# Kernel tuning notes

Measured on AMD Instinct MI355X. Metric: run time of the kernel, lower is better.

Reference implementation:

```python
"""Hybrid bidirectional encoder trunk: interleaved chunked gMLP spatial-gating mixer and banded
windowed grouped-query attention with per-head sink logits and a shared T5 relative-position bias.
Each layer is followed by a gated MLP with a centred depthwise convolution over positions.

Inputs:
  x_prompt (BATCH, SEQ, D_MODEL), x_sample (DEC_BATCH, DEC_SEQ, D_MODEL), plus weights.
Outputs:
  (y_prompt (BATCH, SEQ, D_MODEL), y_sample (DEC_BATCH, DEC_SEQ, D_MODEL)), both produced by the
  same DEPTH layers with the same parameter arrays.
"""
import jax, jax.numpy as jnp
from jax import lax
import numpy as np

D_MODEL = 2048
BATCH = 2
SEQ = 8192
DEPTH = 4
DEC_BATCH = 2
DEC_SEQ = 4096

N_MIXERS = 2
N_A_LAYERS = (DEPTH + 1) // 2
N_B_LAYERS = DEPTH // 2
CHUNK = 128
A_WIDTH = D_MODEL
A_GROUPS = 8
A_GROUP_DIM = A_WIDTH // A_GROUPS
HEAD_DIM = 128
N_HEADS = D_MODEL // HEAD_DIM
N_KV_HEADS = 4
Q_PER_KV = N_HEADS // N_KV_HEADS
WINDOW = 128
BLOCK = 128
N_BUCKETS = 32
MAX_DISTANCE = 128
D_FF = ((8 * D_MODEL // 3) + 255) // 256 * 256
CONV_WIDTH = 3
EPS = 1e-6


def rmsnorm(x, g):
    xf = x.astype(jnp.float32)
    y = xf * lax.rsqrt(jnp.mean(xf * xf, axis=-1, keepdims=True) + EPS)
    return (y * g.astype(jnp.float32)).astype(x.dtype)


def _relative_bucket(rel):
    """T5 bidirectional bucket of (key_pos - query_pos); static integer array."""
    half = N_BUCKETS // 2
    max_exact = half // 2
    ret = (rel > 0).astype(np.int32) * half
    n = np.abs(rel)
    nf = np.maximum(n, 1).astype(np.float32)
    large = max_exact + (np.log(nf / max_exact) / np.log(MAX_DISTANCE / max_exact)
                         * (half - max_exact)).astype(np.int32)
    large = np.minimum(large, half - 1)
    return (ret + np.where(n < max_exact, n, large)).astype(np.int32)


def _band_bucket_mask(n_blocks, seq_len):
    """bucket (BLOCK, 3*BLOCK) and validity mask (n_blocks, BLOCK, 3*BLOCK) for banded blocks."""
    a = np.arange(BLOCK)[:, None]
    c = np.arange(3 * BLOCK)[None, :]
    rel = c - BLOCK - a
    bucket = _relative_bucket(rel)
    in_window = np.abs(rel) <= WINDOW
    key_pos = np.arange(n_blocks)[:, None, None] * BLOCK + (c - BLOCK)[None]
    mask = (key_pos >= 0) & (key_pos < seq_len) & in_window[None]
    return bucket, mask


def mixer_a(h, w_in, b_in, v_norm, w_s, b_s, w_out):
    """Chunked gMLP spatial gating: u * (W_s v + b) per channel group within 128-token chunks."""
    B, S, _ = h.shape
    nc = S // CHUNK
    z = jax.nn.gelu(h @ w_in + b_in)
    u, v = jnp.split(z, 2, axis=-1)
    v = rmsnorm(v, v_norm).reshape(B, nc, CHUNK, A_GROUPS, A_GROUP_DIM)
    s = jnp.einsum('gpq,bnqgc->bnpgc', w_s, v) + b_s.T[None, None, :, :, None]
    y = u * s.reshape(B, S, A_WIDTH)
    return y @ w_out


def mixer_b(h, rel_bias, w_qkv, sink, w_out):
    """Windowed GQA (|i-j| <= WINDOW) in banded 128-blocks, T5 relative bias, per-head sink."""
    B, S, _ = h.shape
    nb = S // BLOCK
    qkv = h @ w_qkv
    q, k, v = jnp.split(qkv, [N_HEADS * HEAD_DIM, (N_HEADS + N_KV_HEADS) * HEAD_DIM], axis=-1)
    q = q.reshape(B, nb, BLOCK, N_KV_HEADS, Q_PER_KV, HEAD_DIM)

    def windows(t):
        t = t.reshape(B, S, N_KV_HEADS, HEAD_DIM)
        tp = jnp.pad(t, ((0, 0), (BLOCK, BLOCK), (0, 0), (0, 0)))
        tp = tp.reshape(B, nb + 2, BLOCK, N_KV_HEADS, HEAD_DIM)
        return jnp.concatenate([tp[:, :-2], tp[:, 1:-1], tp[:, 2:]], axis=2)

    kw, vw = windows(k), windows(v)
    bucket, mask = _band_bucket_mask(nb, S)
    bias = rel_bias.astype(jnp.float32)[bucket]
    bias = bias.transpose(2, 0, 1).reshape(N_KV_HEADS, Q_PER_KV, BLOCK, 3 * BLOCK)
    logits = jnp.einsum('bnqkgd,bnckd->bnkgqc', q, kw,
                        preferred_element_type=jnp.float32) * (HEAD_DIM ** -0.5) + bias
    logits = jnp.where(mask[None, :, None, None], logits, -jnp.inf)
    sink_l = sink.astype(jnp.float32).reshape(N_KV_HEADS, Q_PER_KV, 1, 1)
    m = jnp.maximum(jnp.max(logits, axis=-1, keepdims=True), sink_l)
    p = jnp.exp(logits - m)
    denom = jnp.sum(p, axis=-1, keepdims=True) + jnp.exp(sink_l - m)
    p = (p / denom).astype(vw.dtype)
    o = jnp.einsum('bnkgqc,bnckd->bnqkgd', p, vw).reshape(B, S, N_HEADS * HEAD_DIM)
    return o @ w_out


def conv_ffn(h, w_in, conv_w, conv_b, w_out):
    """Gated MLP with centred depthwise conv (width 3) between up-projection and activation."""
    z = h @ w_in
    zp = jnp.pad(z, ((0, 0), (1, 1), (0, 0)))
    z = zp[:, :-2] * conv_w[0] + zp[:, 1:-1] * conv_w[1] + zp[:, 2:] * conv_w[2] + conv_b
    g, u = jnp.split(z, 2, axis=-1)
    return (jax.nn.silu(g) * u) @ w_out


def trunk(x, rel_bias, mix_norm, ffn_norm, final_norm,
          a_w_in, a_b_in, a_v_norm, a_w_s, a_b_s, a_w_out,
          b_w_qkv, b_sink, b_w_out,
          f_w_in, f_conv_w, f_conv_b, f_w_out):
    for i in range(DEPTH):
        h = rmsnorm(x, mix_norm[i])
        j = i // N_MIXERS
        if i % N_MIXERS == 0:
            x = x + mixer_a(h, a_w_in[j], a_b_in[j], a_v_norm[j], a_w_s[j], a_b_s[j], a_w_out[j])
        else:
            x = x + mixer_b(h, rel_bias, b_w_qkv[j], b_sink[j], b_w_out[j])
        h = rmsnorm(x, ffn_norm[i])
        x = x + conv_ffn(h, f_w_in[i], f_conv_w[i], f_conv_b[i], f_w_out[i])
    return rmsnorm(x, final_norm)


def setup_inputs(seed: int = 0) -> dict:
    key = jax.random.key(seed)
    ks = jax.random.split(key, 20)
    f32 = jnp.float32

    def nrm(k, shape, scale):
        return jax.random.normal(k, shape, f32) * scale

    qkv_dim = (N_HEADS + 2 * N_KV_HEADS) * HEAD_DIM
    return {
        "x_prompt": nrm(ks[0], (BATCH, SEQ, D_MODEL), 1.0),
        "x_sample": nrm(ks[1], (DEC_BATCH, DEC_SEQ, D_MODEL), 1.0),
        "rel_bias": nrm(ks[2], (N_BUCKETS, N_HEADS), 0.5),
        "mix_norm": 1.0 + nrm(ks[3], (DEPTH, D_MODEL), 0.02),
        "ffn_norm": 1.0 + nrm(ks[4], (DEPTH, D_MODEL), 0.02),
        "final_norm": 1.0 + nrm(ks[5], (D_MODEL,), 0.02),
        "a_w_in": nrm(ks[6], (N_A_LAYERS, D_MODEL, 2 * A_WIDTH), D_MODEL ** -0.5),
        "a_b_in": nrm(ks[7], (N_A_LAYERS, 2 * A_WIDTH), 0.02),
        "a_v_norm": 1.0 + nrm(ks[8], (N_A_LAYERS, A_WIDTH), 0.02),
        "a_w_s": nrm(ks[9], (N_A_LAYERS, A_GROUPS, CHUNK, CHUNK), CHUNK ** -0.5),
        "a_b_s": 1.0 + nrm(ks[10], (N_A_LAYERS, A_GROUPS, CHUNK), 0.02),
        "a_w_out": nrm(ks[11], (N_A_LAYERS, A_WIDTH, D_MODEL), A_WIDTH ** -0.5),
        "b_w_qkv": nrm(ks[12], (N_B_LAYERS, D_MODEL, qkv_dim), D_MODEL ** -0.5),
        "b_sink": nrm(ks[13], (N_B_LAYERS, N_HEADS), 0.5),
        "b_w_out": nrm(ks[14], (N_B_LAYERS, N_HEADS * HEAD_DIM, D_MODEL), (N_HEADS * HEAD_DIM) ** -0.5),
        "f_w_in": nrm(ks[15], (DEPTH, D_MODEL, 2 * D_FF), D_MODEL ** -0.5),
        "f_conv_w": nrm(ks[16], (DEPTH, CONV_WIDTH, 2 * D_FF), CONV_WIDTH ** -0.5),
        "f_conv_b": nrm(ks[17], (DEPTH, 2 * D_FF), 0.02),
        "f_w_out": nrm(ks[18], (DEPTH, D_FF, D_MODEL), D_FF ** -0.5),
    }


def reference(x_prompt, x_sample, rel_bias, mix_norm, ffn_norm, final_norm,
              a_w_in, a_b_in, a_v_norm, a_w_s, a_b_s, a_w_out,
              b_w_qkv, b_sink, b_w_out,
              f_w_in, f_conv_w, f_conv_b, f_w_out):
    y_prompt = trunk(x_prompt, rel_bias, mix_norm, ffn_norm, final_norm,
                     a_w_in, a_b_in, a_v_norm, a_w_s, a_b_s, a_w_out,
                     b_w_qkv, b_sink, b_w_out,
                     f_w_in, f_conv_w, f_conv_b, f_w_out)
    y_sample = trunk(x_sample, rel_bias, mix_norm, ffn_norm, final_norm,
                     a_w_in, a_b_in, a_v_norm, a_w_s, a_b_s, a_w_out,
                     b_w_qkv, b_sink, b_w_out,
                     f_w_in, f_conv_w, f_conv_b, f_w_out)
    return (y_prompt, y_sample)
```

## Files before the change

### kernel.hip

```cpp
#include <hip/hip_runtime.h>
#include <hip/hip_cooperative_groups.h>
#include <cstdio>
#include <cstdint>
namespace cg = cooperative_groups;
#ifndef MK_COOP
#define MK_COOP 1
#endif
namespace pg8 {
#define PG8_LAS __attribute__((address_space(3)))
typedef unsigned short bf16_t;
typedef short bf16x8 __attribute__((ext_vector_type(8)));
typedef float f32x4 __attribute__((ext_vector_type(4)));
typedef unsigned u32x4 __attribute__((ext_vector_type(4)));
constexpr int BM = 256, BK = 64, HALF = 128, HTB = HALF * BK * 2  , STAGE_BYTES = 8 * HTB, NXCD = 8, WGM = 4;

__host__ __device__ __forceinline__ int lds_byte(int r, int c) { const int st = (r >> 4) * 2 + (c >> 5), rr = r & 15, cc = c & 31, ob = rr * 64 + cc * 2; return st * 1024 + (ob ^ (((ob >> 9) & 1) << 5)); }
__host__ __device__ __forceinline__ void stage_rc(int b, int& R, int& C) { const int st = b / 1024, sb = b % 1024, swz = sb ^ (((sb >> 9) & 1) << 5); R = (st >> 1) * 16 + swz / 64; C = (st & 1) * 32 + (swz % 64) / 2; }
__host__ __device__ __forceinline__ int perm32(int rho) { const int n = rho >> 4, i = rho & 15; return 8 * (i >> 2) + 4 * n + (i & 3); }

struct Unit { int pm, pn; };
struct Gemm { const bf16_t* A; const bf16_t* Bt; int M, N, K; };

struct StaticOrder {
    int nM, nN, nwg, G, c;
    __host__ __device__ void init(int M, int N, int G_, int c_) { nM = M / BM; nN = N / BM; nwg = nM * nN; G = G_; c = c_; }
    __host__ __device__ bool next(int i, Unit& u) const {
        const long L = (long)i * G + c; if (L >= nwg) return false;
        int wgid = (int)L; { const int q = nwg / NXCD, r = nwg % NXCD, xcd = wgid % NXCD, off = wgid / NXCD; wgid = (xcd < r ? xcd * (q + 1) : r * (q + 1) + (xcd - r) * q) + off; }
        const int nig = WGM * nN, gid = wgid / nig, fm = gid * WGM, gsz = (nM - fm) < WGM ? (nM - fm) : WGM;
        u.pm = fm + ((wgid % nig) % gsz); u.pn = (wgid % nig) / gsz; return true;
    }
    __device__ __forceinline__ void a_ready(const Unit&) const {}
    __device__ __forceinline__ void done(const Unit&) const {}
};

__device__ __forceinline__ unsigned cvt_pk_bf16(float lo, float hi) { unsigned r; asm volatile("v_cvt_pk_bf16_f32 %0, %1, %2" : "=v"(r) : "v"(lo), "v"(hi)); return r; }

constexpr int MROWS = 24576;
constexpr float NORM_EPS = 1e-6f;
typedef unsigned long long stat_t;
constexpr float STAT_SCALE = 16777216.0f, STAT_INV = 1.0f / 16777216.0f;
__device__ __forceinline__ stat_t stat_fix(float ss) { return (stat_t)(ss * STAT_SCALE + 0.5f); }
__device__ __forceinline__ float rstd2048(const stat_t* rs, int row) { return rsqrtf((float)rs[row] * (STAT_INV / 2048.0f) + NORM_EPS); }
__device__ __forceinline__ float gelu_tanh(float x) {
    const float t = x * (1.5957691216057308f + 0.07135481627f * x * x);
    const float e = __builtin_amdgcn_exp2f(-1.4426950408889634f * t);
    return x * __builtin_amdgcn_rcpf(1.0f + e);
}
__device__ __forceinline__ bf16_t f2bf_rne(float f) { return (bf16_t)(cvt_pk_bf16(f, 0.f) & 0xffffu); }

struct EpiGeluUV {
    static constexpr bool PERM = true, AFTER_DRAIN = false, APERM = true, I8 = false;
    const stat_t* rs; const float* bias; bf16_t* U; bf16_t* VT; stat_t* rsv;
    __device__ __forceinline__ void operator()(const f32x4 (&acc)[2][2][4][2], const Unit& u, int wr, int wc, int fr_, int fq_) const {
        int fr = fr_, fq = fq_; asm volatile("" : "+v"(fr), "+v"(fq));
        typedef unsigned u32x2v __attribute__((ext_vector_type(2)));
        const int rowb = u.pm * BM + wr * 64 + 4 * fr, colt = u.pn * BM, cl = wc * 32 + 8 * fq;
        f32x4 bv[2][2];
#pragma unroll
        for (int bj = 0; bj < 2; ++bj)
#pragma unroll
            for (int n = 0; n < 2; ++n) bv[bj][n] = *(const f32x4*)(bias + colt + bj * HALF + cl + 4 * n);
        const bool isV = u.pn >= 8;
        float rr[2][4];
#pragma unroll
        for (int ai = 0; ai < 2; ++ai)
#pragma unroll
            for (int m = 0; m < 4; ++m) rr[ai][m] = rstd2048(rs, rowb + ai * HALF + m);
#pragma unroll
        for (int ai = 0; ai < 2; ++ai) {
            float ss[4] = {0.f, 0.f, 0.f, 0.f};
#pragma unroll
            for (int bj = 0; bj < 2; ++bj) {
                float v[4][8];
#pragma unroll
                for (int m = 0; m < 4; ++m)
#pragma unroll
                    for (int n = 0; n < 2; ++n)
#pragma unroll
                        for (int j = 0; j < 4; ++j) v[m][4 * n + j] = gelu_tanh(acc[ai][bj][m][n][j] * rr[ai][m] + bv[bj][n][j]);
                if (!isV) {
#pragma unroll
                    for (int m = 0; m < 4; ++m) {
                        u32x4 w; w.x = cvt_pk_bf16(v[m][0], v[m][1]); w.y = cvt_pk_bf16(v[m][2], v[m][3]); w.z = cvt_pk_bf16(v[m][4], v[m][5]); w.w = cvt_pk_bf16(v[m][6], v[m][7]);
                        *(u32x4*)(U + (size_t)(rowb + ai * HALF + m) * 2048 + colt + bj * HALF + cl) = w; }
                } else {
                    const int c0 = colt - 2048 + bj * HALF + cl, row = rowb + ai * HALF;
                    bf16_t* vp = VT + ((size_t)(row >> 7) * 2048 + c0) * 128 + (row & 127);
#pragma unroll
                    for (int j = 0; j < 8; ++j) {
                        u32x2v w; w.x = cvt_pk_bf16(v[0][j], v[1][j]); w.y = cvt_pk_bf16(v[2][j], v[3][j]);
                        *(u32x2v*)(vp + (size_t)j * 128) = w;
#pragma unroll
                        for (int m = 0; m < 4; ++m) ss[m] += v[m][j] * v[m][j];
                    }
                }
            }
            if (isV) {
#pragma unroll
                for (int m = 0; m < 4; ++m) { float s = ss[m]; s += __shfl_xor(s, 16); s += __shfl_xor(s, 32); if (fq == 0) atomicAdd(rsv + rowb + ai * HALF + m, stat_fix(s)); }
            }
        }
    }
};
struct EpiResid {
    static constexpr bool PERM = true, AFTER_DRAIN = false, APERM = false, I8 = false;
    bf16_t* XB; stat_t* rs_next;
    __device__ __forceinline__ void operator()(const f32x4 (&acc)[2][2][4][2], const Unit& u, int wr, int wc, int fr, int fq) const {
        const int row0 = u.pm * BM + wr * 64 + fr, col0 = u.pn * BM + wc * 32 + 8 * fq;
        u32x4 xv[2][4][2];
#pragma unroll
        for (int ai = 0; ai < 2; ++ai)
#pragma unroll
            for (int m = 0; m < 4; ++m)
#pragma unroll
                for (int bj = 0; bj < 2; ++bj) xv[ai][m][bj] = *(const u32x4*)(XB + (size_t)(row0 + ai * HALF + m * 16) * 2048 + col0 + bj * HALF);
#pragma unroll
        for (int ai = 0; ai < 2; ++ai)
#pragma unroll
            for (int m = 0; m < 4; ++m) {
                const int row = row0 + ai * HALF + m * 16; bf16_t* p = XB + (size_t)row * 2048 + col0; float ss = 0.f;
#pragma unroll
                for (int bj = 0; bj < 2; ++bj) {
                    u32x4 w;
#pragma unroll
                    for (int k = 0; k < 4; ++k) {
                        const float lo = __uint_as_float(xv[ai][m][bj][k] << 16) + acc[ai][bj][m][k >> 1][(k & 1) * 2], hi = __uint_as_float(xv[ai][m][bj][k] & 0xffff0000u) + acc[ai][bj][m][k >> 1][(k & 1) * 2 + 1];
                        const unsigned pk = cvt_pk_bf16(lo, hi); w[k] = pk;
                        const float rl = __uint_as_float(pk << 16), rh = __uint_as_float(pk & 0xffff0000u);
                        ss += rl * rl + rh * rh;
                    }
                    *(u32x4*)(p + bj * HALF) = w;
                }
                ss += __shfl_xor(ss, 16); ss += __shfl_xor(ss, 32); if (fq == 0) atomicAdd(rs_next + row, stat_fix(ss));
            }
    }
};
struct EpiQKV {
    static constexpr bool PERM = true, AFTER_DRAIN = false, APERM = true, I8 = true;
    const stat_t* rs; bf16_t* Q; bf16_t* Kb; bf16_t* VT; float qscale; const float* sx; const float* sw;
    __device__ __forceinline__ void operator()(const f32x4 (&acc)[2][2][4][2], const Unit& u, int wr, int wc, int fr_, int fq_) const {
        int fr = fr_, fq = fq_; asm volatile("" : "+v"(fr), "+v"(fq));
        typedef unsigned u32x2v __attribute__((ext_vector_type(2)));
        const int rowb = u.pm * BM + wr * 64 + 4 * fr, colt = u.pn * BM, cl = wc * 32 + 8 * fq;
        const bool isq = u.pn < 8;
        const unsigned long long ob = (unsigned long long)(isq ? Q : Kb);
        bf16_t* obase = (bf16_t*)(((unsigned long long)(unsigned)__builtin_amdgcn_readfirstlane((int)(ob >> 32)) << 32) | (unsigned)__builtin_amdgcn_readfirstlane((int)ob));
        const int oldc = isq ? 2048 : 512, ocol = isq ? colt : colt - 2048;
        float rr[2][4];
#pragma unroll
        for (int ai = 0; ai < 2; ++ai)
#pragma unroll
            for (int m = 0; m < 4; ++m) { rr[ai][m] = rstd2048(rs, rowb + ai * HALF + m) * sx[rowb + ai * HALF + m]; if (isq) rr[ai][m] *= qscale; }
        typedef int i32x4 __attribute__((ext_vector_type(4)));
        f32x4 swv[2][2];
#pragma unroll
        for (int bj = 0; bj < 2; ++bj)
#pragma unroll
            for (int n = 0; n < 2; ++n) swv[bj][n] = *(const f32x4*)(sw + colt + bj * HALF + cl + 4 * n);
#define QV(ai_, bj_, m_, n_) (__builtin_convertvector(__builtin_bit_cast(i32x4, acc[ai_][bj_][m_][n_]), f32x4) * swv[bj_][n_])
#pragma unroll
        for (int ai = 0; ai < 2; ++ai)
#pragma unroll
            for (int bj = 0; bj < 2; ++bj) {
                if (u.pn < 10) {
#pragma unroll
                    for (int m = 0; m < 4; ++m) {
                        const f32x4 v0 = QV(ai, bj, m, 0) * rr[ai][m], v1 = QV(ai, bj, m, 1) * rr[ai][m]; const int row = rowb + ai * HALF + m;
                        u32x4 w; w.x = cvt_pk_bf16(v0[0], v0[1]); w.y = cvt_pk_bf16(v0[2], v0[3]); w.z = cvt_pk_bf16(v1[0], v1[1]); w.w = cvt_pk_bf16(v1[2], v1[3]);
                        *(u32x4*)(obase + (size_t)row * oldc + ocol + bj * HALF + cl) = w; }
                } else {
                    bf16_t* vp = VT + (size_t)(colt - 2560 + bj * HALF + cl) * MROWS + rowb + ai * HALF;
#pragma unroll
                    for (int n = 0; n < 2; ++n) {
                        const f32x4 q0 = QV(ai, bj, 0, n) * rr[ai][0], q1 = QV(ai, bj, 1, n) * rr[ai][1], q2 = QV(ai, bj, 2, n) * rr[ai][2], q3 = QV(ai, bj, 3, n) * rr[ai][3];
#pragma unroll
                        for (int j = 0; j < 4; ++j) {
                            u32x2v w; w.x = cvt_pk_bf16(q0[j], q1[j]); w.y = cvt_pk_bf16(q2[j], q3[j]);
                            *(u32x2v*)(vp + (size_t)(4 * n + j) * MROWS) = w; } }
                }
            }
    }
#undef QV
};
__device__ __forceinline__ float dpp_shr1(float old, float v) { return __builtin_bit_cast(float, __builtin_amdgcn_update_dpp(__builtin_bit_cast(int, old), __builtin_bit_cast(int, v), 0x111, 0xf, 0xf, false)); }
__device__ __forceinline__ float dpp_shl1(float old, float v) { return __builtin_bit_cast(float, __builtin_amdgcn_update_dpp(__builtin_bit_cast(int, old), __builtin_bit_cast(int, v), 0x101, 0xf, 0xf, false)); }
__device__ __forceinline__ float fma_s(float a, float b, float c) { float d; asm("v_fma_f32 %0, %1, %2, %3" : "=v"(d) : "v"(a), "v"(b), "v"(c)); return d; }
__device__ __forceinline__ float silu_f(float g) { return g * __builtin_amdgcn_rcpf(1.0f + __builtin_amdgcn_exp2f(-1.4426950408889634f * g)); }
struct EpiConvGate {
    static constexpr bool PERM = true, AFTER_DRAIN = false, APERM = true, I8 = true;
    static constexpr int DFF_ = 5632, NZ_ = 11264;
    const stat_t* rs; const float* cw; const float* cb; bf16_t* ACT; float* HZ; PG8_LAS unsigned char* xch; const float* sx; const float* sw;
    __device__ __forceinline__ void operator()(const f32x4 (&acc)[2][2][4][2], const Unit& u, int wr, int wc, int fr_, int fq_) const {
        typedef unsigned u32x2v __attribute__((ext_vector_type(2)));
        int fr = fr_, fq = fq_; asm volatile("" : "+v"(fr), "+v"(fq));
        f32x4 z[2][2][4][2];
        const int rowb = u.pm * BM + wr * 64 + 4 * fr;
        f32x4 swv[2][2];
#pragma unroll
        for (int bj = 0; bj < 2; ++bj)
#pragma unroll
            for (int n = 0; n < 2; ++n) swv[bj][n] = *(const f32x4*)(sw + u.pn * BM + bj * HALF + wc * 32 + 8 * fq + 4 * n);
#pragma unroll
        for (int ai = 0; ai < 2; ++ai)
#pragma unroll
            for (int m = 0; m < 4; ++m) { const float r = rstd2048(rs, rowb + ai * HALF + m) * sx[rowb + ai * HALF + m];
#pragma unroll
                for (int bj = 0; bj < 2; ++bj)
#pragma unroll
                    for (int n = 0; n < 2; ++n) { typedef int i32x4 __attribute__((ext_vector_type(4)));
                        z[ai][bj][m][n] = __builtin_convertvector(__builtin_bit_cast(i32x4, acc[ai][bj][m][n]), f32x4) * (swv[bj][n] * r); } }
        PG8_LAS f32x4* X4 = (PG8_LAS f32x4*)xch;
#define XIDX(wr_, ai_, fl_) ((((((wr_) * 4 + wc) * 2 + (ai_)) * 2 + (fl_)) * 4 + fq) * 4)
#pragma unroll
        for (int ai = 0; ai < 2; ++ai) {
            if (fr == 0) {
#pragma unroll
                for (int bj = 0; bj < 2; ++bj)
// ... 139 lines not shown
        for (int t = 0; t < nt; t += 2) {
            const bool last = (t == nt - 2);
            const char* a1 = cA + (size_t)(t + 1) * kstep;
            const char* a2 = last ? nA : cA + (size_t)(t + 2) * kstep; const char* b2 = last ? nB : cB + (size_t)(t + 2) * kstep;
            const char* a3 = a2 + kstep; const char* b3 = b2 + kstep;
            if (last && has_next) S.a_ready(nxt);
            if constexpr (SP2) {
            PG8_LDB(B0, 0, 0); PG8_LDB(B1, 0, 1); PG8_SCHED; PG8_LDA(At, 0, 0); PG8_STAGE(PG8_SA(1, 1), a1 + hstep, voffA);
            PG8_WAIT_V(8); PG8_WAIT_L(0); PG8_BAR; PG8_MMA(0, 0, At, B0); PG8_MMA(0, 1, At, B1); PG8_BAR; PG8_SCHED;
            PG8_LDA(At, 0, 1); PG8_STAGE(PG8_SB(0, 0), b2, voffB); PG8_STAGE(PG8_SB(0, 1), b2 + hstep, voffB); PG8_STAGE(PG8_SA(0, 0), a2, voffA);
            PG8_WAIT_V(8); PG8_WAIT_L(0); PG8_BAR; PG8_MMA(1, 0, At, B0); PG8_MMA(1, 1, At, B1); PG8_BAR; PG8_SCHED;
            PG8_LDB(B0, 1, 0); PG8_LDB(B1, 1, 1); PG8_SCHED; PG8_LDA(At, 1, 0); PG8_STAGE(PG8_SA(0, 1), a2 + hstep, voffA);
            PG8_WAIT_V(8); PG8_WAIT_L(0); PG8_BAR; PG8_MMA(0, 0, At, B0); PG8_MMA(0, 1, At, B1); PG8_BAR; PG8_SCHED;
            PG8_LDA(At, 1, 1); PG8_STAGE(PG8_SB(1, 0), b3, voffB); PG8_STAGE(PG8_SB(1, 1), b3 + hstep, voffB); PG8_STAGE(PG8_SA(1, 0), a3, voffA);
            PG8_WAIT_V(8); PG8_WAIT_L(0); PG8_BAR; PG8_MMA(1, 0, At, B0); PG8_MMA(1, 1, At, B1); PG8_BAR; PG8_SCHED;
            } else {
            PG8_LDB(B0, 0, 0); PG8_SCHED; PG8_LDA(At, 0, 0); PG8_STAGE(PG8_SA(1, 1), a1 + hstep, voffA);
            PG8_WAIT_L(8); PG8_BAR; PG8_WAIT_L(0); PG8_MMA(0, 0, At, B0); PG8_BAR; PG8_SCHED;
            PG8_LDB(B1, 0, 1); PG8_STAGE(PG8_SB(0, 0), b2, voffB);
            PG8_BAR; PG8_WAIT_L(0); PG8_MMA(0, 1, At, B1); PG8_BAR;
            PG8_LDA(At, 0, 1); PG8_STAGE(PG8_SA(0, 0), a2, voffA);
            PG8_BAR; PG8_WAIT_L(0); PG8_MMA(1, 0, At, B0); PG8_BAR; PG8_SCHED;
            PG8_STAGE(PG8_SB(0, 1), b2 + hstep, voffB);
            PG8_WAIT_V(6); PG8_BAR; PG8_MMA(1, 1, At, B1); PG8_BAR;
            PG8_LDB(B0, 1, 0); PG8_SCHED; PG8_LDA(At, 1, 0); PG8_STAGE(PG8_SA(0, 1), a2 + hstep, voffA);
            PG8_WAIT_L(8); PG8_BAR; PG8_WAIT_L(0); PG8_MMA(0, 0, At, B0); PG8_BAR; PG8_SCHED;
            PG8_LDB(B1, 1, 1); PG8_STAGE(PG8_SB(1, 0), b3, voffB);
            PG8_BAR; PG8_WAIT_L(0); PG8_MMA(0, 1, At, B1); PG8_BAR;
            PG8_LDA(At, 1, 1); PG8_STAGE(PG8_SA(1, 0), a3, voffA);
            PG8_BAR; PG8_WAIT_L(0); PG8_MMA(1, 0, At, B0); PG8_BAR; PG8_SCHED;
            PG8_STAGE(PG8_SB(1, 1), b3 + hstep, voffB);
            PG8_WAIT_V(6); PG8_BAR; PG8_MMA(1, 1, At, B1); PG8_BAR;
            }
        }
        if constexpr (ALIGN_EPI) { if (wr == 0) PG8_BAR; }
        if constexpr (!Epi::AFTER_DRAIN) { E(acc, cur, wr, wc, fr, fq); S.done(cur); }
        if (!has_next) break;
#pragma unroll
        for (int a = 0; a < 2; ++a)
#pragma unroll
            for (int b = 0; b < 2; ++b)
#pragma unroll
                for (int m = 0; m < 4; ++m)
#pragma unroll
                    for (int n = 0; n < 2; ++n) acc[a][b][m][n] = (f32x4){0.f, 0.f, 0.f, 0.f};
        cur = nxt; cA = nA; cB = nB; ++ui;
        if constexpr (ALIGN_EPI) { if (wr == 1) PG8_BAR; }
    }
    PG8_WAIT_V(0);
    if constexpr (!ALIGN_EPI) { if (wr == 0) PG8_BAR; }
    PG8_BAR;
    if constexpr (Epi::AFTER_DRAIN) { E.fused(acc, cur, wr, wc, fr, fq, lds, wid, lane); S.done(cur); }
#undef PG8_SA
#undef PG8_SB
#undef PG8_STAGE
#undef PG8_LDA
#undef PG8_LDB
#undef PG8_MMA
#undef PG8_WAIT_V
#undef PG8_WAIT_L
#undef PG8_BAR
#undef PG8_SCHED
}
}

constexpr int NW = 8;
constexpr int M = 24576, DM = 2048, DFF = 5632, NZ = 2 * DFF, NQKV = 3072, AW = 2048;
constexpr int SEQ_P = 8192, SEQ_S = 4096, ROWS_P = 2 * SEQ_P;
constexpr float EPS = 1e-6f, LOG2E = 1.4426950408889634f;
constexpr size_t MiB = 1u << 20;
constexpr size_t WS_RS = 0;
constexpr size_t WS_BAR = 3 * MiB;
constexpr size_t WS_W = 4 * MiB;
constexpr size_t SZ_AIN = (size_t)4096 * 2048 * 2, SZ_SQ = (size_t)2048 * 2048 * 2, SZ_QKV = (size_t)3072 * 2048 * 2, SZ_FIN = (size_t)NZ * 2048 * 2, SZ_FOUT = (size_t)2048 * DFF * 2;
constexpr size_t WS_AIN = WS_W, WS_AOUT = WS_AIN + 2 * SZ_AIN, WS_BQKV = WS_AOUT + 2 * SZ_SQ, WS_BOUT = WS_BQKV + 2 * SZ_QKV, WS_FIN = WS_BOUT + 2 * SZ_SQ, WS_FOUT = WS_FIN + 4 * SZ_FIN;
constexpr size_t WS_XB = WS_FOUT + 4 * SZ_FOUT;
constexpr size_t SZ_ROWS = (size_t)M * 2048 * 2;
constexpr size_t WS_ACT = WS_XB + SZ_ROWS;
constexpr size_t WS_HZ = WS_ACT + (size_t)M * DFF * 2;
constexpr size_t WS_R = WS_HZ + (size_t)96 * 4 * NZ * 4;
constexpr size_t WS_XQ = WS_R + 3 * SZ_ROWS;
constexpr size_t WS_FINQ = WS_XQ + (size_t)M * 2048;
constexpr size_t WS_QKVQ = WS_FINQ + (size_t)4 * NZ * 2048;
constexpr size_t WS_END = WS_QKVQ + (size_t)2 * NQKV * 2048;
constexpr size_t WS_SWQ = 3 * MiB + 524288;
constexpr size_t WS_SX = 3 * MiB + 131072, WS_SW = 3 * MiB + 262144;
constexpr size_t R_U = 0, R_VT2 = SZ_ROWS, R_Y = 2 * SZ_ROWS;
constexpr size_t R_Q = 0, R_K = SZ_ROWS, R_VTA = R_K + (size_t)M * 512 * 2, R_O = R_VTA + (size_t)M * 512 * 2;
constexpr int XCH_OFF = 131072, BARST_OFF = 131072 + 8192, LDS_BYTES = 131072 + 8192 + 16;

#define LAS __attribute__((address_space(3)))
typedef unsigned short bf16;
typedef float f32x4 __attribute__((ext_vector_type(4)));
typedef short bf16x8 __attribute__((ext_vector_type(8)));
typedef unsigned u32x4v __attribute__((ext_vector_type(4)));
typedef unsigned u32x2v __attribute__((ext_vector_type(2)));
using pg8::cvt_pk_bf16; using pg8::stat_t; using pg8::stat_fix; using pg8::STAT_INV;
__device__ __forceinline__ float bf_lo(unsigned w) { return __uint_as_float(w << 16); }
__device__ __forceinline__ float bf_hi(unsigned w) { return __uint_as_float(w & 0xffff0000u); }
__device__ __forceinline__ float wave_sum(float v) {
#pragma unroll
    for (int o = 1; o < 64; o <<= 1) v += __shfl_xor(v, o);
    return v;
}

struct Args { const float* in[19]; float* out; unsigned char* ws; int ph_lo, ph_hi, coop, pad; };

__device__ __forceinline__ void transpose_item(const float* W, int K, int N, bf16* WT, const float* gain, LAS float* scr, int item, int lane, bool ffn_perm) {
    const int nblk = N / 64, kb = item / nblk, nb = item % nblk, k0 = 64 * kb, n0 = 64 * nb;
    int d0 = n0; if (ffn_perm) { const int half = n0 >= DFF, cc = n0 - half * DFF; d0 = (cc >> 7) * 256 + half * 128 + (cc & 127); }
    const int lr = lane >> 4, lc = (lane & 15) * 4;
    const float* src = W + (size_t)(k0 + lr) * N + n0 + lc;
    f32x4 v[16];
#pragma unroll
    for (int i = 0; i < 16; ++i) v[i] = __builtin_nontemporal_load((const f32x4*)(src + (size_t)(4 * i) * N));
#pragma unroll
    for (int i = 0; i < 16; ++i) { LAS float* d = scr + (4 * i + lr) * 65 + lc; d[0] = v[i][0]; d[1] = v[i][1]; d[2] = v[i][2]; d[3] = v[i][3]; }
    asm volatile("s_waitcnt lgkmcnt(0)" ::: "memory");
    const int c = lane & 7;
    f32x4 g0 = (f32x4){1.f, 1.f, 1.f, 1.f}, g1 = g0;
    if (gain) { g0 = *(const f32x4*)(gain + k0 + 8 * c); g1 = *(const f32x4*)(gain + k0 + 8 * c + 4); }
#pragma unroll
    for (int j = 0; j < 8; ++j) { const int n = (lane >> 3) + 8 * j; const LAS float* s = scr + (8 * c) * 65 + n;
        u32x4v o; o.x = cvt_pk_bf16(s[0 * 65] * g0[0], s[1 * 65] * g0[1]); o.y = cvt_pk_bf16(s[2 * 65] * g0[2], s[3 * 65] * g0[3]); o.z = cvt_pk_bf16(s[4 * 65] * g1[0], s[5 * 65] * g1[1]); o.w = cvt_pk_bf16(s[6 * 65] * g1[2], s[7 * 65] * g1[3]);
        *(u32x4v*)(WT + (size_t)(d0 + n) * K + k0 + 8 * c) = o; }
    asm volatile("s_waitcnt lgkmcnt(0)" ::: "memory");
}
__device__ __forceinline__ void transpose_matrix(const float* W, int K, int N, bf16* WT, const float* gain, LAS float* scr, int gw, int ngw, int lane, bool ffn_perm = false) {
    const int items = (K / 64) * (N / 64);
    for (int it = gw; it < items; it += ngw) transpose_item(W, K, N, WT, gain, scr, it, lane, ffn_perm);
}
__device__ __forceinline__ void prologue_phase(const Args& a, LAS unsigned char* lds, int tid, int wave, int lane) {
    unsigned char* ws = a.ws;
    const int G = gridDim.x, gw = blockIdx.x * NW + wave, ngw = G * NW;
    { stat_t* z = (stat_t*)(ws + WS_RS) + M; const int n = 10 * M; for (int i = blockIdx.x * 512 + tid; i < n; i += G * 512) z[i] = 0ull; }
    LAS float* scr = (LAS float*)(lds + wave * 16640);
    const float* mixn = a.in[3]; const float* ffnn = a.in[4];
#pragma unroll 1
    for (int j = 0; j < 2; ++j) {
        transpose_matrix(a.in[6] + (size_t)j * 2048 * 4096, 2048, 4096, (bf16*)(ws + WS_AIN + j * SZ_AIN), mixn + (2 * j) * 2048, scr, gw, ngw, lane);
        transpose_matrix(a.in[11] + (size_t)j * 2048 * 2048, 2048, 2048, (bf16*)(ws + WS_AOUT + j * SZ_SQ), nullptr, scr, gw, ngw, lane);
        transpose_matrix(a.in[12] + (size_t)j * 2048 * 3072, 2048, 3072, (bf16*)(ws + WS_BQKV + j * SZ_QKV), mixn + (2 * j + 1) * 2048, scr, gw, ngw, lane);
        transpose_matrix(a.in[14] + (size_t)j * 2048 * 2048, 2048, 2048, (bf16*)(ws + WS_BOUT + j * SZ_SQ), nullptr, scr, gw, ngw, lane);
    }
#pragma unroll 1
    for (int i = 0; i < 4; ++i) {
        transpose_matrix(a.in[15] + (size_t)i * 2048 * NZ, 2048, NZ, (bf16*)(ws + WS_FIN + i * SZ_FIN), ffnn + i * 2048, scr, gw, ngw, lane, true);
        transpose_matrix(a.in[18] + (size_t)i * DFF * 2048, DFF, 2048, (bf16*)(ws + WS_FOUT + i * SZ_FOUT), nullptr, scr, gw, ngw, lane);
    }
    stat_t* rs0 = (stat_t*)(ws + WS_RS); bf16* XB = (bf16*)(ws + WS_XB);
    for (int row = gw; row < M; row += ngw) {
        const float* src = row < ROWS_P ? a.in[0] + (size_t)row * DM : a.in[1] + (size_t)(row - ROWS_P) * DM;
        float ss = 0.f;
#pragma unroll
        for (int j = 0; j < 8; ++j) {
            const f32x4 v = *(const f32x4*)(src + j * 256 + lane * 4);
            u32x2v w; w.x = cvt_pk_bf16(v[0], v[1]); w.y = cvt_pk_bf16(v[2], v[3]);
            const float r0 = bf_lo(w.x), r1 = bf_hi(w.x), r2 = bf_lo(w.y), r3 = bf_hi(w.y);
            ss += (r0 * r0 + r1 * r1) + (r2 * r2 + r3 * r3);
            *(u32x2v*)(XB + (size_t)row * DM + j * 256 + lane * 4) = w;
        }
        ss = wave_sum(ss);
        if (lane == 0) rs0[row] = stat_fix(ss);
    }
}

__device__ __forceinline__ void a2_phase(LAS unsigned char* lds, const float* Wsp, const float* bs, const float* vn, const stat_t* rsv, const bf16* U, const bf16* VT, bf16* Y,
                                         int tid, int wave, int lane) {
    const int fr = lane & 15, fq = lane >> 4;
    const int q4 = (tid & 31) * 4, p0 = tid >> 5;
    const int crow = 8 * (fr >> 2) + (fr & 3);
    for (int unit = blockIdx.x; unit < 192 * 8; unit += gridDim.x) {
        const int g = unit & 7, chunk = unit >> 3, row0 = chunk * 128;
        f32x4 wv[8];
#pragma unroll
        for (int i = 0; i < 8; ++i) wv[i] = *(const f32x4*)(Wsp + (size_t)(g * 128 + p0 + 16 * i) * 128 + q4);
        stat_t sq[4];
#pragma unroll
        for (int k = 0; k < 4; ++k) sq[k] = rsv[row0 + q4 + k];
        bf16x8 vf[2][4];
#pragma unroll
        for (int cf = 0; cf < 2; ++cf)
#pragma unroll
            for (int ks = 0; ks < 4; ++ks) vf[cf][ks] = *(const bf16x8*)(VT + ((size_t)chunk * 2048 + 256 * g + 32 * wave + crow + 4 * cf) * 128 + 32 * ks + 8 * fq);
        const int c0 = 256 * g + 32 * wave + 8 * fq;
        u32x4v uu[8]; float bsv[8];
#pragma unroll
        for (int pf = 0; pf < 8; ++pf) { uu[pf] = *(const u32x4v*)(U + (size_t)(row0 + 16 * pf + fr) * AW + c0); bsv[pf] = bs[g * 128 + 16 * pf + fr]; }
        const f32x4 vn0 = *(const f32x4*)(vn + c0), vn1 = *(const f32x4*)(vn + c0 + 4);
        __syncthreads();
        float rv[4];
#pragma unroll
        for (int k = 0; k < 4; ++k) rv[k] = rsqrtf((float)sq[k] * (STAT_INV / 2048.f) + EPS);
#pragma unroll
        for (int i = 0; i < 8; ++i) {
            u32x2v o; o.x = cvt_pk_bf16(wv[i][0] * rv[0], wv[i][1] * rv[1]); o.y = cvt_pk_bf16(wv[i][2] * rv[2], wv[i][3] * rv[3]);
            *(LAS u32x2v*)(lds + ((p0 + 16 * i) * 136 + q4) * 2) = o;
        }
        __syncthreads();
        f32x4 acc[8][2];
#pragma unroll
        for (int pf = 0; pf < 8; ++pf)
#pragma unroll
            for (int cf = 0; cf < 2; ++cf) acc[pf][cf] = (f32x4){0.f, 0.f, 0.f, 0.f};
#pragma unroll
        for (int pf = 0; pf < 8; ++pf)
#pragma unroll
            for (int ks = 0; ks < 4; ++ks) {
                const bf16x8 wf = *(const LAS bf16x8*)(lds + ((16 * pf + fr) * 136 + 32 * ks + 8 * fq) * 2);
#pragma unroll
                for (int cf = 0; cf < 2; ++cf) acc[pf][cf] = __builtin_amdgcn_mfma_f32_16x16x32_bf16(vf[cf][ks], wf, acc[pf][cf], 0, 0, 0);
            }
#pragma unroll
        for (int pf = 0; pf < 8; ++pf) {
            const float b = bsv[pf]; const f32x4 s0 = acc[pf][0], s1 = acc[pf][1]; const u32x4v u4 = uu[pf];
            u32x4v o;
            o.x = cvt_pk_bf16(bf_lo(u4.x) * (s0[0] * vn0[0] + b), bf_hi(u4.x) * (s0[1] * vn0[1] + b));
            o.y = cvt_pk_bf16(bf_lo(u4.y) * (s0[2] * vn0[2] + b), bf_hi(u4.y) * (s0[3] * vn0[3] + b));
// ... 225 lines not shown

__device__ __forceinline__ unsigned xb_ld(unsigned* p)              { return __hip_atomic_load(p, __ATOMIC_RELAXED, __HIP_MEMORY_SCOPE_AGENT); }
__device__ __forceinline__ unsigned xb_add(unsigned* p, unsigned v) { return __hip_atomic_fetch_add(p, v, __ATOMIC_RELAXED, __HIP_MEMORY_SCOPE_AGENT); }
__device__ __forceinline__ unsigned xb_xcc_id() { return (unsigned)__builtin_amdgcn_s_getreg((3 << 11) | 20) & 0xFu; }
#define XB_SPIN(cond, bar) do { unsigned _sp = 0; while (cond) { __builtin_amdgcn_s_sleep(1); \
    if ((++_sp & 255u) == 0u) { if (xb_ld(&(bar)[XB_TMO])) break; if (_sp > XB_SPIN_CAP) { atomicAdd(&(bar)[XB_TMO], 1u); break; } } } } while (0)

struct XcdBarrier {
    unsigned* bar; unsigned x;
    volatile LAS unsigned* st;
};

__device__ __forceinline__ XcdBarrier xcd_barrier_post(unsigned* bar, volatile LAS unsigned* st) {
    XcdBarrier b; b.bar = bar; b.x = xb_xcc_id(); b.st = st;
    if (threadIdx.x == 0) (void)xb_add(&bar[XB_XCNT(b.x)], 1u);
    return b;
}
__device__ __forceinline__ void xcd_barrier_complete(unsigned* bar, unsigned x, unsigned& nloc, unsigned& nx) {
    const unsigned G = gridDim.x * gridDim.y * gridDim.z;
    unsigned sum, cnt, mine, sp = 0u;
    for (;;) {
        sum = 0u; cnt = 0u; mine = 0u;
#pragma unroll
        for (unsigned j = 0; j < 16; ++j) { const unsigned c = xb_ld(&bar[XB_XCNT(j)]); sum += c; cnt += (c > 0u) ? 1u : 0u; mine = (j == x) ? c : mine; }
        if (sum == G) break;
        __builtin_amdgcn_s_sleep(1);
        if ((++sp & 255u) == 0u) { if (xb_ld(&bar[XB_TMO])) break; if (sp > XB_SPIN_CAP) { atomicAdd(&bar[XB_TMO], 1u); break; } }
    }
    nloc = mine > 0u ? mine : 1u; nx = cnt > 0u ? cnt : 1u;
}

__device__ __forceinline__ void xcd_barrier(const XcdBarrier& b) {
    asm volatile("s_waitcnt vmcnt(0)" ::: "memory");
    __syncthreads();
    if (threadIdx.x == 0) {
        unsigned* bar = b.bar;
        __builtin_amdgcn_s_waitcnt(0);
        unsigned nloc = b.st[0], nx = b.st[1];
        if (nloc == 0u) { xcd_barrier_complete(bar, b.x, nloc, nx); b.st[0] = nloc; b.st[1] = nx; }
        const unsigned old = xb_add(&bar[XB_XSUB(b.x)], 1u);
        const unsigned gen = old / nloc;
        if (old + 1u == (gen + 1u) * nloc) {
            __builtin_amdgcn_fence(__ATOMIC_RELEASE, "agent");
            asm volatile("s_waitcnt vmcnt(0)" ::: "memory");
            const unsigned og = xb_add(&bar[XB_TOP], 1u);
            const unsigned tg = og / nx;
            if (og + 1u == (tg + 1u) * nx) xb_add(&bar[XB_TOPGEN], 1u);
            else XB_SPIN(xb_ld(&bar[XB_TOPGEN]) == tg, bar);
            __builtin_amdgcn_fence(__ATOMIC_ACQUIRE, "agent");
            xb_add(&bar[XB_XGEN(b.x)], 1u);
            asm volatile("s_waitcnt vmcnt(0)" ::: "memory");
        } else {
            XB_SPIN(xb_ld(&bar[XB_XGEN(b.x)]) == gen, bar);
            __builtin_amdgcn_fence(__ATOMIC_ACQUIRE, "agent");
            asm volatile("s_waitcnt vmcnt(0)" ::: "memory");
        }
    }
    __syncthreads();
}

constexpr int N_PHASES = 35;
__global__ void __launch_bounds__(NW * 64, 2) fwd_kernel(Args a) {
    extern __shared__ __attribute__((aligned(16))) unsigned char lds_raw[];
    LAS unsigned char* lds = (LAS unsigned char*)lds_raw;
    unsigned char* ws = a.ws;
    stat_t* RS = (stat_t*)(ws + WS_RS); stat_t* RSV = RS + 9 * M;
    bf16* XB = (bf16*)(ws + WS_XB); bf16* ACT = (bf16*)(ws + WS_ACT); unsigned char* R = ws + WS_R;
    const int G = gridDim.x;
    if (threadIdx.x < 4) ((LAS unsigned*)(lds + BARST_OFF))[threadIdx.x] = 0u;
    if (a.ph_lo == 0 && blockIdx.x == 0) { unsigned* bw = (unsigned*)(ws + WS_BAR); for (int i = threadIdx.x; i < XCD_BAR_WORDS; i += NW * 64) bw[i] = 0u; }
    __syncthreads();
    XcdBarrier bar; bar.bar = (unsigned*)(ws + WS_BAR); bar.x = 0; bar.st = (volatile LAS unsigned*)(lds + BARST_OFF);
#pragma unroll 1
    for (int ph = a.ph_lo; ph < a.ph_hi; ++ph) {
        int tid_ = threadIdx.x; asm volatile("" : "+v"(tid_));
        const int tid = tid_, lane = tid & 63, wave = __builtin_amdgcn_readfirstlane(tid >> 6);
        int bx_ = blockIdx.x; asm volatile("" : "+s"(bx_)); const int bx = bx_;
        if (ph == 0) prologue_phase(a, lds, tid, wave, lane);
        else if (ph == 1) { quant_rows_phase((const bf16*)(ws + WS_FIN), ws + WS_FINQ, (float*)(ws + WS_SW), 4 * NZ, wave, lane);
                            quant_rows_phase((const bf16*)(ws + WS_BQKV), ws + WS_QKVQ, (float*)(ws + WS_SWQ), 2 * NQKV, wave, lane); }
        else if (ph == N_PHASES - 1) final_phase(XB, a.out, RS + 8 * M, a.in[5], wave, lane);
        else {
            const int li = (ph - 2) / 8, sp8 = (ph - 2) % 8, j = li >> 1; const bool isA = (li & 1) == 0;
            if (sp8 == 0 && isA) continue;
            const int sp = sp8 == 0 ? -1 : (sp8 < 4 ? sp8 - 1 : sp8 - 2);
            if (sp8 == 0 || sp8 == 4) quant_rows_phase(XB, ws + WS_XQ, (float*)(ws + WS_SX), M, wave, lane); else
            if (sp == 0 && isA) {
                pg8::Gemm g{XB, (const bf16*)(ws + WS_AIN + j * SZ_AIN), M, 4096, 2048}; pg8::StaticOrder S; S.init(M, 4096, G, bx);
                pg8::EpiGeluUV E{RS + (2 * li) * M, a.in[7] + j * 4096, (bf16*)(R + R_U), (bf16*)(R + R_VT2), RSV + j * M};
                pg8::gemm_phase<pg8::EpiGeluUV, pg8::StaticOrder, true, true>(lds, g, S, E);
            } else if (sp == 0) {
                pg8::Gemm g{(const bf16*)(ws + WS_XQ), (const bf16*)(ws + WS_QKVQ + (size_t)j * NQKV * 2048), M, NQKV, 1024}; pg8::StaticOrder S; S.init(M, NQKV, G, bx);
                pg8::EpiQKV E{RS + (2 * li) * M, (bf16*)(R + R_Q), (bf16*)(R + R_K), (bf16*)(R + R_VTA), 0.08838834764831845f * LOG2E, (const float*)(ws + WS_SX), (const float*)(ws + WS_SWQ) + (size_t)j * NQKV};
                pg8::gemm_phase<pg8::EpiQKV, pg8::StaticOrder, true, true>(lds, g, S, E);
            } else if (sp == 1 && isA) {
                a2_phase(lds, a.in[9] + (size_t)j * 8 * 128 * 128, a.in[10] + j * 8 * 128, a.in[8] + j * 2048, RSV + j * M, (const bf16*)(R + R_U), (const bf16*)(R + R_VT2), (bf16*)(R + R_Y), tid, wave, lane);
            } else if (sp == 1) {
                attn_phase(lds, (const bf16*)(R + R_Q), (const bf16*)(R + R_K), (const bf16*)(R + R_VTA), (bf16*)(R + R_O), a.in[2], a.in[13] + j * 16, tid, wave, lane);
            } else if (sp == 2 || sp == 5) {
                const bf16* A; const bf16* Bt; int K; stat_t* rsn;
                if (sp == 2) { A = isA ? (const bf16*)(R + R_Y) : (const bf16*)(R + R_O); Bt = isA ? (const bf16*)(ws + WS_AOUT + j * SZ_SQ) : (const bf16*)(ws + WS_BOUT + j * SZ_SQ); K = 2048; rsn = RS + (2 * li + 1) * M; }
                else { A = ACT; Bt = (const bf16*)(ws + WS_FOUT + li * SZ_FOUT); K = DFF; rsn = RS + (2 * li + 2) * M; }
                pg8::Gemm g{A, Bt, M, 2048, K}; pg8::StaticOrder S; S.init(M, 2048, G, bx);
                pg8::EpiResid E{XB, rsn};
                pg8::gemm_phase<pg8::EpiResid, pg8::StaticOrder, true, true>(lds, g, S, E);
            } else if (sp == 3) {
                pg8::Gemm g{(const bf16*)(ws + WS_XQ), (const bf16*)(ws + WS_FINQ + (size_t)li * NZ * 2048), M, NZ, 1024}; pg8::StaticOrder S; S.init(M, NZ, G, bx);
                pg8::EpiConvGate E{RS + (2 * li + 1) * M, a.in[16] + (size_t)li * 3 * NZ, a.in[17] + (size_t)li * NZ, ACT, (float*)(ws + WS_HZ), lds + XCH_OFF, (const float*)(ws + WS_SX), (const float*)(ws + WS_SW) + (size_t)li * NZ};
                pg8::gemm_phase<pg8::EpiConvGate, pg8::StaticOrder, true, true>(lds, g, S, E);
            } else {
                ffn_fix_phase((const float*)(ws + WS_HZ), a.in[16] + (size_t)li * 3 * NZ, a.in[17] + (size_t)li * NZ, ACT, tid);
            }
        }
        if (a.coop && ph + 1 < a.ph_hi) {
            if (ph == 0) { cg::this_grid().sync(); bar = xcd_barrier_post((unsigned*)(ws + WS_BAR), (volatile LAS unsigned*)(lds + BARST_OFF)); }
            else xcd_barrier(bar);
        }
    }
}

extern "C" void kernel_launch(void* const* d_in, const int* in_sizes, int n_in, void* d_out, int out_size, void* d_ws, size_t ws_size, hipStream_t stream) {
    static int grid = 0;
    if (grid == 0) {
        if (n_in != 19 || out_size != M * DM || ws_size < WS_END) { fprintf(stderr, "kernel_launch: unexpected shapes (n_in %d out %d ws %zu need %zu)\n", n_in, out_size, ws_size, (size_t)WS_END); grid = -1; return; }
        int dev = 0, cus = 0, per_cu = 0;
        hipGetDevice(&dev); hipDeviceGetAttribute(&cus, hipDeviceAttributeMultiprocessorCount, dev);
        hipFuncSetAttribute((const void*)fwd_kernel, hipFuncAttributeMaxDynamicSharedMemorySize, LDS_BYTES);
        if (hipOccupancyMaxActiveBlocksPerMultiprocessor(&per_cu, (const void*)fwd_kernel, NW * 64, LDS_BYTES) != hipSuccess || per_cu < 1) { fprintf(stderr, "kernel_launch: occupancy query says %d\n", per_cu); per_cu = 1; }
        (void)hipGetLastError();
        grid = cus > 0 ? cus : 256;
    }
    if (grid < 0) return;
    Args a{};
    for (int i = 0; i < 19; ++i) a.in[i] = (const float*)d_in[i];
    a.out = (float*)d_out; a.ws = (unsigned char*)d_ws; a.pad = 0;
#if MK_COOP
    a.ph_lo = 0; a.ph_hi = N_PHASES; a.coop = 1;
    void* kargs[] = {&a};
    hipError_t e = hipLaunchCooperativeKernel((const void*)fwd_kernel, dim3(grid), dim3(NW * 64), kargs, LDS_BYTES, stream);
    if (e != hipSuccess) fprintf(stderr, "cooperative launch failed: %s (grid %d)\n", hipGetErrorString(e), grid);
#else
    a.coop = 0;
    for (int ph = 0; ph < N_PHASES; ++ph) { a.ph_lo = ph; a.ph_hi = ph + 1; hipLaunchKernelGGL(fwd_kernel, dim3(grid), dim3(NW * 64), LDS_BYTES, stream, a); }
#endif
}
```

Measured before the change: 7.402 ms.

## Fuse int8 row quantization into residual GEMM epilogue with cross-workgroup row-max sync

```diff
diff --git a/kernel.hip b/kernel.hip
--- a/kernel.hip
+++ b/kernel.hip
@@ -103,11 +103,15 @@
         }
     }
 };
-struct EpiResid {
+template <size_t OFF_XQ, size_t OFF_SX, size_t OFF_Q> struct EpiResid {
     static constexpr bool PERM = true, AFTER_DRAIN = false, APERM = false, I8 = false;
-    bf16_t* XB; stat_t* rs_next;
-    __device__ __forceinline__ void operator()(const f32x4 (&acc)[2][2][4][2], const Unit& u, int wr, int wc, int fr, int fq) const {
+    bf16_t* XB; stat_t* rs_next; unsigned char* wsb; int quse;
+    __device__ __forceinline__ void operator()(const f32x4 (&acc)[2][2][4][2], const Unit& u, int wr, int wc, int fr_, int fq_) const {
+        int tl_ = threadIdx.x; asm volatile("" : "+v"(tl_)); const int fr = tl_ & 15, fq = (tl_ & 63) >> 4; (void)fr_; (void)fq_;
+        typedef unsigned u32x2v __attribute__((ext_vector_type(2)));
         const int row0 = u.pm * BM + wr * 64 + fr, col0 = u.pn * BM + wc * 32 + 8 * fq;
+        const bool do_q = quse >= 0; unsigned* qbase = (unsigned*)(wsb + OFF_Q); unsigned char* XQ = wsb + OFF_XQ; float* sx = (float*)(wsb + OFF_SX);
+        unsigned* rowmax = qbase + (size_t)(do_q ? quse : 0) * MROWS; unsigned* pcnt = qbase + (size_t)6 * MROWS + (size_t)(do_q ? quse : 0) * 6144;
         u32x4 xv[2][4][2];
 #pragma unroll
         for (int ai = 0; ai < 2; ++ai)
@@ -119,21 +123,47 @@
         for (int ai = 0; ai < 2; ++ai)
 #pragma unroll
             for (int m = 0; m < 4; ++m) {
-                const int row = row0 + ai * HALF + m * 16; bf16_t* p = XB + (size_t)row * 2048 + col0; float ss = 0.f;
+                const int row = row0 + ai * HALF + m * 16; bf16_t* p = XB + (size_t)row * 2048 + col0; float ss = 0.f, mxl = 0.f;
 #pragma unroll
                 for (int bj = 0; bj < 2; ++bj) {
-                    u32x4 w;
 #pragma unroll
                     for (int k = 0; k < 4; ++k) {
                         const float lo = __uint_as_float(xv[ai][m][bj][k] << 16) + acc[ai][bj][m][k >> 1][(k & 1) * 2], hi = __uint_as_float(xv[ai][m][bj][k] & 0xffff0000u) + acc[ai][bj][m][k >> 1][(k & 1) * 2 + 1];
-                        const unsigned pk = cvt_pk_bf16(lo, hi); w[k] = pk;
+                        const unsigned pk = cvt_pk_bf16(lo, hi); xv[ai][m][bj][k] = pk;
                         const float rl = __uint_as_float(pk << 16), rh = __uint_as_float(pk & 0xffff0000u);
-                        ss += rl * rl + rh * rh;
+                        ss += rl * rl + rh * rh; mxl = fmaxf(mxl, fmaxf(fabsf(rl), fabsf(rh)));
                     }
-                    *(u32x4*)(p + bj * HALF) = w;
+                    *(u32x4*)(p + bj * HALF) = xv[ai][m][bj];
                 }
                 ss += __shfl_xor(ss, 16); ss += __shfl_xor(ss, 32); if (fq == 0) atomicAdd(rs_next + row, stat_fix(ss));
-            }
+                if (do_q) { mxl = fmaxf(mxl, __shfl_xor(mxl, 16)); mxl = fmaxf(mxl, __shfl_xor(mxl, 32)); if (fq == 0) atomicMax(rowmax + row, __float_as_uint(mxl)); }
+            }
+        if (do_q) {
+            asm volatile("s_waitcnt vmcnt(0)" ::: "memory");
+            unsigned* pc = pcnt + 64 * u.pm;
+            if ((fr | fq) == 0) __hip_atomic_fetch_add(pc, 1u, __ATOMIC_RELAXED, __HIP_MEMORY_SCOPE_AGENT);
+            { unsigned sp = 0; while ((unsigned)__builtin_amdgcn_readfirstlane((int)__hip_atomic_load(pc, __ATOMIC_RELAXED, __HIP_MEMORY_SCOPE_AGENT)) < 64u && ++sp < (1u << 20)) __builtin_amdgcn_s_sleep(2); }
+#pragma unroll
+            for (int ai = 0; ai < 2; ++ai)
+#pragma unroll
+                for (int m = 0; m < 4; ++m) {
+                    const int row = row0 + ai * HALF + m * 16;
+                    const float mx = __uint_as_float(__hip_atomic_load(rowmax + row, __ATOMIC_RELAXED, __HIP_MEMORY_SCOPE_AGENT)), inv = mx > 0.f ? 127.0f / mx : 0.f;
+                    if (u.pn == 0 && wc == 0 && fq == 0) sx[row] = mx * (1.0f / 127.0f);
+#pragma unroll
+                    for (int bj = 0; bj < 2; ++bj) {
+                        u32x2v o;
+#pragma unroll
+                        for (int h = 0; h < 2; ++h) {
+                            const unsigned w0 = xv[ai][m][bj][2 * h], w1 = xv[ai][m][bj][2 * h + 1];
+                            const int q0 = (int)__builtin_rintf(__uint_as_float(w0 << 16) * inv), q1 = (int)__builtin_rintf(__uint_as_float(w0 & 0xffff0000u) * inv);
+                            const int q2 = (int)__builtin_rintf(__uint_as_float(w1 << 16) * inv), q3 = (int)__builtin_rintf(__uint_as_float(w1 & 0xffff0000u) * inv);
+                            o[h] = (unsigned)(q0 & 255) | ((unsigned)(q1 & 255) << 8) | ((unsigned)(q2 & 255) << 16) | ((unsigned)q3 << 24);
+                        }
+                        *(u32x2v*)(XQ + (size_t)row * 2048 + col0 + bj * HALF) = o;
+                    }
+                }
+        }
     }
 };
 struct EpiQKV {
@@ -439,7 +469,9 @@
 constexpr size_t WS_XQ = WS_R + 3 * SZ_ROWS;
 constexpr size_t WS_FINQ = WS_XQ + (size_t)M * 2048;
 constexpr size_t WS_QKVQ = WS_FINQ + (size_t)4 * NZ * 2048;
-constexpr size_t WS_END = WS_QKVQ + (size_t)2 * NQKV * 2048;
+constexpr size_t WS_RMAX = WS_QKVQ + (size_t)2 * NQKV * 2048;
+constexpr size_t WS_PCNT = WS_RMAX + (size_t)6 * M * 4;
+constexpr size_t WS_END = WS_PCNT + (size_t)6 * 96 * 256;
 constexpr size_t WS_SWQ = 3 * MiB + 524288;
 constexpr size_t WS_SX = 3 * MiB + 131072, WS_SW = 3 * MiB + 262144;
 constexpr size_t R_U = 0, R_VT2 = SZ_ROWS, R_Y = 2 * SZ_ROWS;
@@ -490,7 +522,8 @@
 __device__ __forceinline__ void prologue_phase(const Args& a, LAS unsigned char* lds, int tid, int wave, int lane) {
     unsigned char* ws = a.ws;
     const int G = gridDim.x, gw = blockIdx.x * NW + wave, ngw = G * NW;
-    { stat_t* z = (stat_t*)(ws + WS_RS) + M; const int n = 10 * M; for (int i = blockIdx.x * 512 + tid; i < n; i += G * 512) z[i] = 0ull; }
+    { stat_t* z = (stat_t*)(ws + WS_RS) + M; const int n = 10 * M; int i = blockIdx.x * 512 + tid; while (i < n) { z[i] = 0ull; i += G * 512; asm volatile("" : "+v"(i)); } }
+    { unsigned* z = (unsigned*)(ws + WS_RMAX); const int n = (int)((WS_END - WS_RMAX) / 4); int i = blockIdx.x * 512 + tid; while (i < n) { z[i] = 0u; i += G * 512; asm volatile("" : "+v"(i)); } }
     LAS float* scr = (LAS float*)(lds + wave * 16640);
     const float* mixn = a.in[3]; const float* ffnn = a.in[4];
 #pragma unroll 1
@@ -882,7 +915,8 @@
         else if (ph == N_PHASES - 1) final_phase(XB, a.out, RS + 8 * M, a.in[5], wave, lane);
         else {
             const int li = (ph - 2) / 8, sp8 = (ph - 2) % 8, j = li >> 1; const bool isA = (li & 1) == 0;
-            if (sp8 == 0 && isA) continue;
+            const bool fusedq = (G == 256);
+            if ((sp8 == 0 && isA) || (fusedq && (sp8 == 0 || sp8 == 4))) continue;
             const int sp = sp8 == 0 ? -1 : (sp8 < 4 ? sp8 - 1 : sp8 - 2);
             if (sp8 == 0 || sp8 == 4) quant_rows_phase(XB, ws + WS_XQ, (float*)(ws + WS_SX), M, wave, lane); else
             if (sp == 0 && isA) {
@@ -902,8 +936,11 @@
                 if (sp == 2) { A = isA ? (const bf16*)(R + R_Y) : (const bf16*)(R + R_O); Bt = isA ? (const bf16*)(ws + WS_AOUT + j * SZ_SQ) : (const bf16*)(ws + WS_BOUT + j * SZ_SQ); K = 2048; rsn = RS + (2 * li + 1) * M; }
                 else { A = ACT; Bt = (const bf16*)(ws + WS_FOUT + li * SZ_FOUT); K = DFF; rsn = RS + (2 * li + 2) * M; }
                 pg8::Gemm g{A, Bt, M, 2048, K}; pg8::StaticOrder S; S.init(M, 2048, G, bx);
-                pg8::EpiResid E{XB, rsn};
-                pg8::gemm_phase<pg8::EpiResid, pg8::StaticOrder, true, true>(lds, g, S, E);
+                const int quse = (sp == 2) ? li : (li == 0 ? 4 : 5);
+                const int doq = fusedq && (sp == 2 || li == 0 || li == 2);
+                typedef pg8::EpiResid<WS_XQ, WS_SX, WS_RMAX> EpiR;
+                EpiR E{XB, rsn, ws, doq ? quse : -1};
+                pg8::gemm_phase<EpiR, pg8::StaticOrder, true, true>(lds, g, S, E);
             } else if (sp == 3) {
                 pg8::Gemm g{(const bf16*)(ws + WS_XQ), (const bf16*)(ws + WS_FINQ + (size_t)li * NZ * 2048), M, NZ, 1024}; pg8::StaticOrder S; S.init(M, NZ, G, bx);
                 pg8::EpiConvGate E{RS + (2 * li + 1) * M, a.in[16] + (size_t)li * 3 * NZ, a.in[17] + (size_t)li * NZ, ACT, (float*)(ws + WS_HZ), lds + XCH_OFF, (const float*)(ws + WS_SX), (const float*)(ws + WS_SW) + (size_t)li * NZ};
```

After: 7.312 ms (median of 2 runs). No clear change (-1.2%).
